# Kernel tuning notes

Hardware: AMD Instinct MI355X
Metric: run time of the kernel (lower is better)

Reference implementation:

```python
import math
import jax
import jax.numpy as jnp
from jax import lax
import numpy as np

D_MODEL = 1024
BATCH = 4
SEQ = 4096
DEPTH = 2

N_EVEN = (DEPTH + 1) // 2
N_ODD = DEPTH // 2
MIX_WIDTH = D_MODEL
D_FF = 4 * D_MODEL
DEEPNORM_ALPHA = (2.0 * DEPTH) ** 0.25
DEEPNORM_BETA = (8.0 * DEPTH) ** -0.25
LN_EPS = 1e-5
RMS_EPS = 1e-6

HY_DIM = MIX_WIDTH // 2
HY_ORDER = 2
HY_SHORT = 3
HY_EMB = 33
HY_BANDS = (HY_EMB - 1) // 2
HY_FILT_HID = 64
HY_DECAY_TARGET = 1e-2
HY_FAST_DECAY_PCT = 0.3
HY_SLOW_DECAY_PCT = 1.5

GDN_HEADS = 4
GDN_DK = 128
GDN_DV = (MIX_WIDTH - HY_DIM) // GDN_HEADS
GDN_CONV = 5
GDN_CHUNK = 64

HG_HEADS = 4
HG_DK = 128
HG_DV = 128
HG_CHUNK = 64

RW_HEADS = 8
RW_HD = 64
RW_DIM = RW_HEADS * RW_HD
RW_W_LORA = 64
RW_A_LORA = 64
RW_G_LORA = 128
RW_GN_EPS = 64e-5

EVEN_SPLITS = (3 * HY_DIM, GDN_HEADS * GDN_DK, GDN_HEADS * GDN_DK, GDN_HEADS * GDN_DV,
               GDN_HEADS * GDN_DV, 2 * GDN_HEADS, GDN_HEADS)
EVEN_IN = sum(EVEN_SPLITS)
RW_SPLITS = (RW_DIM, RW_DIM, RW_DIM, RW_W_LORA, RW_A_LORA, RW_G_LORA)
RW_IN = sum(RW_SPLITS)
ODD_SPLITS = (HG_HEADS * HG_DK, 2 * HG_HEADS * HG_DK, HG_HEADS * HG_DV, HG_HEADS * HG_DV, RW_IN)
ODD_IN = sum(ODD_SPLITS)


def split_cols(y, sizes):
    return jnp.split(y, [int(s) for s in np.cumsum(sizes)[:-1]], axis=-1)


def layer_norm(x, g, b):
    xf = x.astype(jnp.float32)
    xc = xf - jnp.mean(xf, -1, keepdims=True)
    var = jnp.mean(xc * xc, -1, keepdims=True)
    return (xc * lax.rsqrt(var + LN_EPS) * g + b).astype(x.dtype)


def rms_norm(x, g):
    return x * lax.rsqrt(jnp.mean(x * x, -1, keepdims=True) + RMS_EPS) * g


def l2_normalize(x):
    return x * lax.rsqrt(jnp.sum(x * x, -1, keepdims=True) + 1e-6)


def centred_dwconv(u, w):
    width = w.shape[0]
    return lax.conv_general_dilated(u, w[:, None, :].astype(u.dtype), (1,), [(width // 2, width // 2)],
                                    dimension_numbers=('NWC', 'WIO', 'NWC'),
                                    feature_group_count=u.shape[-1])


def to_chunks(a, chunk):
    z, b, t, h = a.shape[:4]
    a = a.reshape((z, b, t // chunk, chunk, h) + a.shape[4:])
    return jnp.swapaxes(a, 3, 4)


def from_chunks(a):
    a = jnp.swapaxes(a, 3, 4)
    z, b, n, c, h = a.shape[:5]
    return a.reshape((z, b, n * c, h) + a.shape[5:])


def both_directions(a):
    return jnp.stack([a, jnp.flip(a, 1)], 0)


def merge_directions(o):
    return o[0] + jnp.flip(o[1], 1)


def hyena_filters(seq_len, w1, b1, w2, b2, w3, b3, w4, freq):
    pos = jnp.arange(seq_len, dtype=jnp.float32)[:, None]
    t = pos / max(seq_len - 1, 1)
    bands = jnp.linspace(1e-4, HY_BANDS - 1, HY_BANDS, dtype=jnp.float32)[None, :]
    ang = bands * (2.0 * math.pi / seq_len) * pos
    z = jnp.concatenate([t, jnp.cos(ang), -jnp.sin(ang)], -1)
    h = jnp.sin(freq * (z @ w1 + b1))
    h = jnp.sin(freq * (h @ w2 + b2))
    h = jnp.sin(freq * (h @ w3 + b3))
    h = (h @ w4).reshape(seq_len, HY_ORDER, 2, HY_DIM)
    max_decay = math.log(HY_DECAY_TARGET) / HY_FAST_DECAY_PCT
    min_decay = math.log(HY_DECAY_TARGET) / HY_SLOW_DECAY_PCT
    deltas = jnp.abs(jnp.linspace(min_decay, max_decay, HY_DIM, dtype=jnp.float32))
    window = jnp.exp(-t * deltas)
    return h * window[:, None, None, :]


def hyena_long_conv(u, h_fwd, h_bwd, skip):
    seq_len = u.shape[1]
    h_two = jnp.concatenate([h_fwd.at[0].add(h_bwd[0]), jnp.zeros_like(h_fwd[:1]), h_bwd[:0:-1]], axis=0)
    u_f = jnp.fft.rfft(u, n=2 * seq_len, axis=1)
    h_f = jnp.fft.rfft(h_two, n=2 * seq_len, axis=0)
    y = jnp.fft.irfft(u_f * h_f[None], n=2 * seq_len, axis=1)[:, :seq_len]
    return y + u * skip


def hyena_mixer(u, conv_w, conv_b, filt, skip):
    u = centred_dwconv(u, conv_w) + conv_b
    x1, x2, v = jnp.split(u, 3, axis=-1)
    z = v
    for o, gate in enumerate((x1, x2)):
        z = gate * hyena_long_conv(z, filt[:, o, 0], filt[:, o, 1], skip[o])
    return z


def gated_delta_chunked(q, k, v, beta, log_g):
    c = GDN_CHUNK
    q, k, v = (to_chunks(a, c) for a in (q, k, v))
    beta, log_g = (to_chunks(a, c) for a in (beta, log_g))
    dv = v.shape[-1]
    gam = jnp.cumsum(log_g, axis=-1)
    causal = jnp.tril(jnp.ones((c, c), dtype=bool))
    strict = jnp.tril(jnp.ones((c, c), dtype=bool), -1)
    decay = jnp.exp(jnp.where(causal, gam[..., :, None] - gam[..., None, :], -jnp.inf))
    kk = jnp.einsum('zbnhtd,zbnhsd->zbnhts', k, k)
    a_mat = jnp.where(strict, kk * decay * beta[..., :, None], 0.0)
    rhs = jnp.concatenate([v * beta[..., None], k * (beta * jnp.exp(gam))[..., None]], -1)
    sol = lax.linalg.triangular_solve(a_mat + jnp.eye(c, dtype=a_mat.dtype), rhs,
                                      left_side=True, lower=True, unit_diagonal=True)
    u, w = sol[..., :dv], sol[..., dv:]
    attn = jnp.einsum('zbnhtd,zbnhsd->zbnhts', q, k) * decay
    q_dec = q * jnp.exp(gam)[..., None]
    g_last = gam[..., -1]
    k_dec = k * jnp.exp(g_last[..., None] - gam)[..., None]

    def step(state, inp):
        q_c, a_c, u_c, w_c, k_c, g_c = inp
        v_new = u_c - jnp.einsum('zbhcd,zbhde->zbhce', w_c, state)
        out = jnp.einsum('zbhcd,zbhde->zbhce', q_c, state) + jnp.einsum('zbhts,zbhse->zbhte', a_c, v_new)
        state = state * jnp.exp(g_c)[..., None, None] + jnp.einsum('zbhcd,zbhce->zbhde', k_c, v_new)
        return state, out

    xs = tuple(jnp.moveaxis(a, 2, 0) for a in (q_dec, attn, u, w, k_dec, g_last))
    z, b, _, h, _, dk = q.shape
    state0 = jnp.zeros((z, b, h, dk, dv), q.dtype)
    _, out = lax.scan(step, state0, xs)
    return from_chunks(jnp.moveaxis(out, 0, 2))


def gdn_mixer(q, k, v, zgate, a, b, conv_w, a_log, dt_bias, norm_w):
    bsz, seq = q.shape[:2]
    qkv = jax.nn.silu(centred_dwconv(jnp.concatenate([q, k, v], -1), conv_w))
    q, k, v = split_cols(qkv, (GDN_HEADS * GDN_DK, GDN_HEADS * GDN_DK, GDN_HEADS * GDN_DV))
    q = l2_normalize(q.reshape(bsz, seq, GDN_HEADS, GDN_DK)) * GDN_DK ** -0.5
    k = l2_normalize(k.reshape(bsz, seq, GDN_HEADS, GDN_DK))
    v = v.reshape(bsz, seq, GDN_HEADS, GDN_DV)
    beta = jax.nn.sigmoid(b)
    log_g = -jnp.exp(a_log) * jax.nn.softplus(a.reshape(bsz, seq, 2, GDN_HEADS) + dt_bias)
    log_g = jnp.stack([log_g[:, :, 0], jnp.flip(log_g[:, :, 1], 1)], 0)
    o = gated_delta_chunked(both_directions(q), both_directions(k), both_directions(v),
                            both_directions(beta), log_g)
    o = merge_directions(o)
    o = rms_norm(o, norm_w) * jax.nn.silu(zgate.reshape(bsz, seq, GDN_HEADS, GDN_DV))
    return o.reshape(bsz, seq, GDN_HEADS * GDN_DV)


def hgrn2_chunked(q, k, v, log_f):
    c = HG_CHUNK
    q, k, v, log_f = (to_chunks(a, c) for a in (q, k, v, log_f))
    gam = jnp.cumsum(log_f, axis=-2)
    causal = jnp.tril(jnp.ones((c, c), dtype=bool))[..., None]

    def step(state, inp):
        q_c, k_c, v_c, g_c = inp
        inter = jnp.einsum('zbhcd,zbhde->zbhce', q_c * jnp.exp(g_c), state)
        dec = jnp.exp(jnp.where(causal, g_c[..., :, None, :] - g_c[..., None, :, :], -jnp.inf))
        attn = jnp.einsum('zbhtd,zbhsd,zbhtsd->zbhts', q_c, k_c, dec)
        out = inter + jnp.einsum('zbhts,zbhse->zbhte', attn, v_c)
        g_last = g_c[..., -1:, :]
        state = (state * jnp.exp(g_last)[..., 0, :, None]
                 + jnp.einsum('zbhcd,zbhce->zbhde', k_c * jnp.exp(g_last - g_c), v_c))
        return state, out

    xs = tuple(jnp.moveaxis(a, 2, 0) for a in (q, k, v, gam))
    z, b, _, h, _, dk = q.shape
    state0 = jnp.zeros((z, b, h, dk, v.shape[-1]), q.dtype)
    _, out = lax.scan(step, state0, xs)
    return from_chunks(jnp.moveaxis(out, 0, 2))


def hgrn2_mixer(q, f, i, g, lower_bound, norm_w):
    bsz, seq = q.shape[:2]

    def heads(a, d):
        return a.reshape(bsz, seq, HG_HEADS, d)

    q = heads(jax.nn.silu(q), HG_DK)
    fg = lower_bound + (1.0 - lower_bound) * jax.nn.sigmoid(f.reshape(bsz, seq, 2, HG_HEADS * HG_DK))
    fg = fg.reshape(bsz, seq, 2, HG_HEADS, HG_DK)
    fz = jnp.stack([fg[:, :, 0], jnp.flip(fg[:, :, 1], 1)], 0)
    o = hgrn2_chunked(both_directions(q), 1.0 - fz, both_directions(heads(i, HG_DV)), jnp.log(fz))
    o = merge_directions(o)
    o = rms_norm(o, norm_w) * jax.nn.silu(heads(g, HG_DV))
    return o.reshape(bsz, seq, HG_HEADS * HG_DV)


def rwkv7_mixer(u, mu, w0, w2, a0, a2, g2, k_k, k_a, r_k, lnx_w, lnx_b):
    bsz, seq = u.shape[:2]
    prev = jnp.pad(u, ((0, 0), (1, 0), (0, 0)))[:, :-1]
    nxt = jnp.pad(u, ((0, 0), (0, 1), (0, 0)))[:, 1:]
    u = u + mu[0] * (prev - u) + mu[1] * (nxt - u)
    r, k, v, w_lo, a_lo, g_lo = split_cols(u, RW_SPLITS)
    w_raw = w0[:, None, None, :] + jnp.einsum('btr,zrc->zbtc', jnp.tanh(w_lo), w2)
    log_w = -jnp.exp(-jax.nn.softplus(-w_raw) - 0.5)
    a = jax.nn.sigmoid(a0 + a_lo @ a2)
    g = jax.nn.sigmoid(g_lo) @ g2

    def heads(t):
        return t.reshape(t.shape[:-1] + (RW_HEADS, RW_HD))
# ... rest of the reference not shown
```

## Files before the change

kernel.hip:

```cpp
#include <hip/hip_runtime.h>
#include <hip/hip_cooperative_groups.h>
#include <cstdio>
namespace cg = cooperative_groups;
namespace pg8 {
#define PG8_LAS __attribute__((address_space(3)))
typedef unsigned short bf16_t;
typedef short bf16x8 __attribute__((ext_vector_type(8)));
typedef float f32x4 __attribute__((ext_vector_type(4)));
typedef unsigned u32x4 __attribute__((ext_vector_type(4)));
constexpr int BM = 256, BK = 64, HALF = 128, HTB = HALF * BK * 2  , STAGE_BYTES = 8 * HTB, NXCD = 8, WGM = 8;

__host__ __device__ __forceinline__ int lds_byte(int r, int c) { const int st = (r >> 4) * 2 + (c >> 5), rr = r & 15, cc = c & 31, ob = rr * 64 + cc * 2; return st * 1024 + (ob ^ (((ob >> 9) & 1) << 5)); }
__host__ __device__ __forceinline__ void stage_rc(int b, int& R, int& C) { const int st = b / 1024, sb = b % 1024, swz = sb ^ (((sb >> 9) & 1) << 5); R = (st >> 1) * 16 + swz / 64; C = (st & 1) * 32 + (swz % 64) / 2; }
__host__ __device__ __forceinline__ int perm32(int rho) { const int n = rho >> 4, i = rho & 15; return 8 * (i >> 2) + 4 * n + (i & 3); }

struct Unit { int pm, pn; };
struct Gemm { const bf16_t* A; const bf16_t* Bt; int M, N, K; };

struct StaticOrder {
    int nM, nN, nwg, G, c;
    __host__ __device__ void init(int M, int N, int G_, int c_) { nM = M / BM; nN = N / BM; nwg = nM * nN; G = G_; c = c_; }
    __host__ __device__ bool next(int i, Unit& u) const {
        const long L = (long)i * G + c; if (L >= nwg) return false;
        int wgid = (int)L; { const int q = nwg / NXCD, r = nwg % NXCD, xcd = wgid % NXCD, off = wgid / NXCD; wgid = (xcd < r ? xcd * (q + 1) : r * (q + 1) + (xcd - r) * q) + off; }
// ... 521 lines not shown
#pragma unroll
        for (int i = 0; i < 4; ++i) { v[i] = *(const float4*)(TMP + (size_t)row * 1024 + i * 256 + lane * 4); sm += (v[i].x + v[i].y) + (v[i].z + v[i].w); }
        const float mean = wave_sum(sm) * (1.f / 1024.f); float sq = 0.f;
#pragma unroll
        for (int i = 0; i < 4; ++i) { v[i].x -= mean; v[i].y -= mean; v[i].z -= mean; v[i].w -= mean; sq += (v[i].x * v[i].x + v[i].y * v[i].y) + (v[i].z * v[i].z + v[i].w * v[i].w); }
        const float r = rsqrtf(wave_sum(sq) * (1.f / 1024.f) + 1e-5f);
#pragma unroll
        for (int i = 0; i < 4; ++i) { const int col = i * 256 + lane * 4; const float4 gg = *(const float4*)(g + col), bb = *(const float4*)(bt + col);
            const float y0 = v[i].x * r * gg.x + bb.x, y1 = v[i].y * r * gg.y + bb.y, y2 = v[i].z * r * gg.z + bb.z, y3 = v[i].w * r * gg.w + bb.w;
            if (FINAL) *(float4*)(outf + (size_t)row * 1024 + col) = make_float4(y0, y1, y2, y3);
            else { uint2 o; o.x = cvt_pk_bf16(y0, y1); o.y = cvt_pk_bf16(y2, y3); *(uint2*)(XB + (size_t)row * 1024 + col) = o; } }
    }
}

__device__ __forceinline__ float rw_shift(const bf16_t* P1, const float* mu, int tk, int t, int idx) {
    const bf16_t* q = P1 + (size_t)tk * 4352 + 2560 + idx;
    const float u = bf1(q[0]), pv = t > 0 ? bf1(q[-4352]) : 0.f, nx = t < 4095 ? bf1(q[4352]) : 0.f;
    return u + mu[idx] * (pv - u) + mu[1792 + idx] * (nx - u); }

__device__ __forceinline__ void phase_rw_lora(const Params& p, float* lds, int tid, int bid, int nb) {
    const bf16_t* P1 = (const bf16_t*)(p.ws + OFF_P); const float* mu = p.in[21];
    bf16_t* DW0 = (bf16_t*)((unsigned char*)p.out + DO_DW0); bf16_t* DW1 = (bf16_t*)((unsigned char*)p.out + DO_DW1); bf16_t* AA = (bf16_t*)(p.ws + OFF_AA);
    const float* w2 = p.in[23]; const float* a2 = p.in[25];
    float* tw = lds; float* al = lds + 1024;
    for (int it = bid; it < 1024; it += nb) {
#pragma unroll
        for (int k = 0; k < 2; ++k) { const int idx = tid + 512 * k, tt = idx >> 6, c = idx & 63, tk = it * 16 + tt, t = tk & 4095;
            tw[c * 16 + tt] = tanhf(rw_shift(P1, mu, tk, t, 1536 + c)); al[c * 16 + tt] = rw_shift(P1, mu, tk, t, 1600 + c); }
        __syncthreads();
        float a0[16], a1[16], aa[16];
#pragma unroll
        for (int i = 0; i < 16; ++i) { a0[i] = 0.f; a1[i] = 0.f; aa[i] = 0.f; }
#pragma unroll 2
        for (int r = 0; r < 64; ++r) { const float x0 = w2[r * 512 + tid], x1 = w2[32768 + r * 512 + tid], xa = a2[r * 512 + tid];
#pragma unroll
            for (int i4 = 0; i4 < 4; ++i4) { const float4 tv = *(const float4*)(tw + r * 16 + i4 * 4), av = *(const float4*)(al + r * 16 + i4 * 4);
                a0[i4 * 4 + 0] += tv.x * x0; a0[i4 * 4 + 1] += tv.y * x0; a0[i4 * 4 + 2] += tv.z * x0; a0[i4 * 4 + 3] += tv.w * x0;
                a1[i4 * 4 + 0] += tv.x * x1; a1[i4 * 4 + 1] += tv.y * x1; a1[i4 * 4 + 2] += tv.z * x1; a1[i4 * 4 + 3] += tv.w * x1;
                aa[i4 * 4 + 0] += av.x * xa; aa[i4 * 4 + 1] += av.y * xa; aa[i4 * 4 + 2] += av.z * xa; aa[i4 * 4 + 3] += av.w * xa; } }
#pragma unroll
        for (int i = 0; i < 16; ++i) { const size_t o = (size_t)(it * 16 + i) * 512 + tid; DW0[o] = f2bf(a0[i]); DW1[o] = f2bf(a1[i]); AA[o] = f2bf(aa[i]); }
        __syncthreads();
    }
}

#define SCAN_TOK(sg) (b * 4096 + (dir ? 4095 - (sg) : (sg)))
#define SCAN_FLUSH(tile_, bsel_, colbase_) { const int stp = tid >> 4, pr = tid & 15; const int tk = SCAN_TOK((tile_) * 16 + stp); \
        *(unsigned*)(OUT + (size_t)tk * 1024 + (colbase_) + pr * 2) = cvt_pk_bf16(ot[(((bsel_) * 16 + stp) * 32 + pr * 2) * 8], ot[(((bsel_) * 16 + stp) * 32 + pr * 2 + 1) * 8]); }

__device__ __forceinline__ void gdn_scan(const Params& p, int item, float* lds, int tid) {
    const int dir = item >> 6, b = (item >> 4) & 3, h = (item >> 2) & 3, sl = item & 3;
    float* kq = lds; float* vv = lds + 8448; float* sc = vv + 1024; float* ot = sc + 64;
    const bf16_t* QK = (const bf16_t*)(p.ws + OFF_QKVP); const float* SC = (const float*)(p.ws + OFF_SC);
    bf16_t* OUT = dir ? (bf16_t*)((unsigned char*)p.out + DO_OB) : (bf16_t*)(p.ws + OFF_MIX);
    if (tid >= 256) {
        const int lt = tid - 256, st = lt >> 4, pp = lt & 15;
        uint4 aq, ak, av = make_uint4(0, 0, 0, 0), bq = av, bk = av, bv = av; float4 as = make_float4(0.f, 0.f, 0.f, 0.f), bs = as;
#define GL(tile, q_, k_, v_, s_) { const int tk_ = SCAN_TOK((tile) * 16 + st); const bf16_t* row_ = QK + (size_t)tk_ * 1536 + h * 128; \
            q_ = *(const uint4*)(row_ + pp * 8); k_ = *(const uint4*)(row_ + 512 + pp * 8); \
            if (pp < 4) v_ = *(const uint4*)(row_ + 1024 + sl * 32 + pp * 8); \
            if (pp == 4) s_ = *(const float4*)(SC + ((size_t)tk_ * 4 + h) * 4); }
#define GS(buf, q_, k_, v_, s_) { const int el_ = pp * 8, o_ = ((buf) * 16 + st) * 264 + el_ + ((el_ >> 6) << 2); unpack8(k_, kq + o_); unpack8(q_, kq + o_ + 132); \
            if (pp < 4) unpack8(v_, vv + ((buf) * 16 + st) * 32 + pp * 8); \
            if (pp == 4) { sc[((buf) * 16 + st) * 2] = s_.x; sc[((buf) * 16 + st) * 2 + 1] = dir ? s_.z : s_.y; } }
        GL(0, aq, ak, av, as); GS(0, aq, ak, av, as); GL(1, aq, ak, av, as);
        __syncthreads();
        for (int tile = 0; tile < 256; ++tile) {
            if (tile + 2 < 256) GL(tile + 2, bq, bk, bv, bs);
            if (tile + 1 < 256) GS((tile + 1) & 1, aq, ak, av, as);
            aq = bq; ak = bk; av = bv; as = bs;
            __syncthreads();
        }
#undef GL
#undef GS
    } else {
        __builtin_amdgcn_s_setprio(3);
        const int e = tid >> 3, j = tid & 7;
        f32x2_t s2[8];
#pragma unroll
        for (int i = 0; i < 8; ++i) s2[i] = (f32x2_t){0.f, 0.f};
        __syncthreads();
        for (int tile = 0; tile < 256; ++tile) {
            const int buf = tile & 1;
            if (tile > 0) SCAN_FLUSH(tile - 1, buf ^ 1, 512 + h * 128 + sl * 32);
            float oreg[16];
            f32x2_t kb[2][8], qb[2][8]; float vb[2], bb[2], gb[2];
#define GDN_LDSTEP(step_, sl_) { const float* kp = kq + (buf * 16 + (step_)) * 264 + j * 16 + ((j >> 2) << 2); \
                _Pragma("unroll") for (int i = 0; i < 4; ++i) { const float4 kv = *(const float4*)(kp + 4 * i), qv = *(const float4*)(kp + 132 + 4 * i); \
                    kb[sl_][2 * i] = (f32x2_t){kv.x, kv.y}; kb[sl_][2 * i + 1] = (f32x2_t){kv.z, kv.w}; qb[sl_][2 * i] = (f32x2_t){qv.x, qv.y}; qb[sl_][2 * i + 1] = (f32x2_t){qv.z, qv.w}; } \
                vb[sl_] = vv[(buf * 16 + (step_)) * 32 + e]; bb[sl_] = sc[(buf * 16 + (step_)) * 2]; gb[sl_] = sc[(buf * 16 + (step_)) * 2 + 1]; }
            GDN_LDSTEP(0, 0);
#pragma unroll
            for (int step = 0; step < 16; ++step) {
                const int cs = step & 1;
                if (step < 15) GDN_LDSTEP(step + 1, cs ^ 1);
                asm volatile("" ::: "memory");
                const float ve = vb[cs], beta = bb[cs], g = gb[cs];
                f32x2_t a0 = kb[cs][0] * s2[0], a1 = kb[cs][1] * s2[1];
                a0 = fma2(kb[cs][2], s2[2], a0); a1 = fma2(kb[cs][3], s2[3], a1); a0 = fma2(kb[cs][4], s2[4], a0); a1 = fma2(kb[cs][5], s2[5], a1); a0 = fma2(kb[cs][6], s2[6], a0); a1 = fma2(kb[cs][7], s2[7], a1);
                a0 = a0 + a1;
                const float ks = rowsum8(a0.x + a0.y);
                const float tmp = beta * (ve - g * ks);
                const f32x2_t g2 = (f32x2_t){g, g}, t2 = (f32x2_t){tmp, tmp};
#pragma unroll
                for (int i = 0; i < 8; ++i) s2[i] = fma2(s2[i], g2, kb[cs][i] * t2);
                f32x2_t b0 = qb[cs][0] * s2[0], b1 = qb[cs][1] * s2[1];
                b0 = fma2(qb[cs][2], s2[2], b0); b1 = fma2(qb[cs][3], s2[3], b1); b0 = fma2(qb[cs][4], s2[4], b0); b1 = fma2(qb[cs][5], s2[5], b1); b0 = fma2(qb[cs][6], s2[6], b0); b1 = fma2(qb[cs][7], s2[7], b1);
                b0 = b0 + b1;
                oreg[step] = rowsum8(b0.x + b0.y);
            }
#undef GDN_LDSTEP
#pragma unroll
            for (int step = 0; step < 16; ++step) ot[((buf * 16 + step) * 32 + e) * 8 + j] = oreg[step];
            __syncthreads();
        }
        SCAN_FLUSH(255, 1, 512 + h * 128 + sl * 32);
        __builtin_amdgcn_s_setprio(0);
    }
    __syncthreads();
}

__device__ __forceinline__ void hgrn_scan(const Params& p, int item, float* lds, int tid) {
    const int dir = item >> 6, b = (item >> 4) & 3, h = (item >> 2) & 3, sl = item & 3;
    float* kq = lds; float* vv = lds + 8448; float* ot = vv + 1024;
    const bf16_t* P1 = (const bf16_t*)(p.ws + OFF_P);
    bf16_t* OUT = dir ? (bf16_t*)((unsigned char*)p.out + DO_OB) : (bf16_t*)(p.ws + OFF_MIX);
    if (tid >= 256) {
        const int lt = tid - 256, st = lt >> 4, pp = lt & 15;
        float lb[8];
        { const int cb = h * 128 + pp * 8;
#pragma unroll
          for (int i = 0; i < 8; ++i) lb[i] = sigm(p.in[19][512 + cb + i] - p.in[19][cb + i]); }
        uint4 aq, af, av = make_uint4(0, 0, 0, 0), bq = av, bf_ = av, bv = av;
#define HL(tile, q_, f_, v_) { const int tk_ = SCAN_TOK((tile) * 16 + st); const bf16_t* row_ = P1 + (size_t)tk_ * 4352 + h * 128; \
            q_ = *(const uint4*)(row_ + pp * 8); f_ = *(const uint4*)(row_ + 512 + dir * 512 + pp * 8); \
            if (pp < 4) v_ = *(const uint4*)(row_ + 1536 + sl * 32 + pp * 8); }
#define HS(buf, q_, f_, v_) { float t8[8], u8[8]; \
            t8[0] = bflo(q_.x); t8[1] = bfhi(q_.x); t8[2] = bflo(q_.y); t8[3] = bfhi(q_.y); t8[4] = bflo(q_.z); t8[5] = bfhi(q_.z); t8[6] = bflo(q_.w); t8[7] = bfhi(q_.w); \
            u8[0] = bflo(f_.x); u8[1] = bfhi(f_.x); u8[2] = bflo(f_.y); u8[3] = bfhi(f_.y); u8[4] = bflo(f_.z); u8[5] = bfhi(f_.z); u8[6] = bflo(f_.w); u8[7] = bfhi(f_.w); \
            _Pragma("unroll") for (int i = 0; i < 8; ++i) { t8[i] = silu(t8[i]); u8[i] = lb[i] + (1.f - lb[i]) * sigm(u8[i]); } \
            const int el_ = pp * 8; float* d_ = kq + ((buf) * 16 + st) * 264 + el_ + ((el_ >> 6) << 2); \
            *(float4*)d_ = make_float4(u8[0], u8[1], u8[2], u8[3]); *(float4*)(d_ + 4) = make_float4(u8[4], u8[5], u8[6], u8[7]); \
            *(float4*)(d_ + 132) = make_float4(t8[0], t8[1], t8[2], t8[3]); *(float4*)(d_ + 136) = make_float4(t8[4], t8[5], t8[6], t8[7]); \
            if (pp < 4) unpack8(v_, vv + ((buf) * 16 + st) * 32 + pp * 8); }
        uint4 cq = av, cf = av, cv = av;
        HL(0, aq, af, av); HS(0, aq, af, av); HL(1, aq, af, av); HL(2, bq, bf_, bv);
        __syncthreads();
        for (int tile = 0; tile < 256; ++tile) {
            if (tile + 3 < 256) HL(tile + 3, cq, cf, cv);
            if (tile + 1 < 256) HS((tile + 1) & 1, aq, af, av);
            aq = bq; af = bf_; av = bv; bq = cq; bf_ = cf; bv = cv;
            __syncthreads();
        }
#undef HL
#undef HS
    } else {
        __builtin_amdgcn_s_setprio(3);
        const int e = tid >> 3, j = tid & 7;
        f32x2_t s2[8];
#pragma unroll
        for (int i = 0; i < 8; ++i) s2[i] = (f32x2_t){0.f, 0.f};
        __syncthreads();
        for (int tile = 0; tile < 256; ++tile) {
            const int buf = tile & 1;
            if (tile > 0) SCAN_FLUSH(tile - 1, buf ^ 1, h * 128 + sl * 32);
            float oreg[16];
            f32x2_t fb[3][8], qb[3][8]; float vb[3];
#define HG_LDSTEP(step_, sl_) { const float* kp = kq + (buf * 16 + (step_)) * 264 + j * 16 + ((j >> 2) << 2); \
                _Pragma("unroll") for (int i = 0; i < 4; ++i) { const float4 kv = *(const float4*)(kp + 4 * i), qv = *(const float4*)(kp + 132 + 4 * i); \
                    fb[sl_][2 * i] = (f32x2_t){kv.x, kv.y}; fb[sl_][2 * i + 1] = (f32x2_t){kv.z, kv.w}; qb[sl_][2 * i] = (f32x2_t){qv.x, qv.y}; qb[sl_][2 * i + 1] = (f32x2_t){qv.z, qv.w}; } \
                vb[sl_] = vv[(buf * 16 + (step_)) * 32 + e]; }
            HG_LDSTEP(0, 0); HG_LDSTEP(1, 1);
#pragma unroll
            for (int step = 0; step < 16; ++step) {
                const int cs = step % 3;
                if (step < 14) HG_LDSTEP(step + 2, (step + 2) % 3);
                asm volatile("" ::: "memory");
                const f32x2_t v2 = (f32x2_t){vb[cs], vb[cs]};
#pragma unroll
                for (int i = 0; i < 8; ++i) s2[i] = fma2(fb[cs][i], s2[i] - v2, v2);
                f32x2_t b0 = qb[cs][0] * s2[0], b1 = qb[cs][1] * s2[1];
                b0 = fma2(qb[cs][2], s2[2], b0); b1 = fma2(qb[cs][3], s2[3], b1); b0 = fma2(qb[cs][4], s2[4], b0); b1 = fma2(qb[cs][5], s2[5], b1); b0 = fma2(qb[cs][6], s2[6], b0); b1 = fma2(qb[cs][7], s2[7], b1);
                b0 = b0 + b1;
                oreg[step] = rowsum8(b0.x + b0.y);
            }
#undef HG_LDSTEP
#pragma unroll
            for (int step = 0; step < 16; ++step) ot[((buf * 16 + step) * 32 + e) * 8 + j] = oreg[step];
            __syncthreads();
        }
        SCAN_FLUSH(255, 1, h * 128 + sl * 32);
        __builtin_amdgcn_s_setprio(0);
    }
    __syncthreads();
}

__device__ __forceinline__ void rwkv_scan(const Params& p, int item, float* lds, int tid) {
    const int dir = item >> 6, b = (item >> 4) & 3, hh = (item >> 1) & 7, half = item & 1;
    float* tl = lds;
    float* ot = lds + 2 * 16 * 384;
    const bf16_t* P1 = (const bf16_t*)(p.ws + OFF_P);
    bf16_t* OUT = dir ? (bf16_t*)((unsigned char*)p.out + DO_OB) : (bf16_t*)(p.ws + OFF_MIX);
    if (tid >= 256) {
        const bf16_t* DW = (const bf16_t*)((unsigned char*)p.out + (dir ? DO_DW1 : DO_DW0)); const bf16_t* AA = (const bf16_t*)(p.ws + OFF_AA);
        const int lt = tid - 256, st = lt >> 4, cq = lt & 15, ch = hh * 64 + cq * 4;
        const float* mu = p.in[21];
        float m0[3][4], m1[3][4], a0c[4], w0c[4], kkc[4], kac[4];
#pragma unroll
        for (int q = 0; q < 4; ++q) {
#pragma unroll
            for (int s3 = 0; s3 < 3; ++s3) { m0[s3][q] = mu[s3 * 512 + ch + q]; m1[s3][q] = mu[1792 + s3 * 512 + ch + q]; }
            a0c[q] = p.in[24][ch + q]; w0c[q] = p.in[22][dir * 512 + ch + q]; kkc[q] = p.in[27][ch + q]; kac[q] = p.in[28][ch + q]; }
        uint2 au[3][3], bu[3][3], adw, ada, bdw, bda;
#define RL(tile, u_, dw_, da_) { const int tk_ = SCAN_TOK((tile) * 16 + st), t_ = tk_ & 4095; const bf16_t* row_ = P1 + (size_t)tk_ * 4352 + 2560 + ch; \
            const int po_ = t_ > 0 ? -4352 : 0, no_ = t_ < 4095 ? 4352 : 0; \
            _Pragma("unroll") for (int s3 = 0; s3 < 3; ++s3) { u_[1][s3] = *(const uint2*)(row_ + s3 * 512); u_[0][s3] = *(const uint2*)(row_ + po_ + s3 * 512); u_[2][s3] = *(const uint2*)(row_ + no_ + s3 * 512); \
                if (t_ == 0) u_[0][s3] = make_uint2(0u, 0u); if (t_ == 4095) u_[2][s3] = make_uint2(0u, 0u); } \
            dw_ = *(const uint2*)(DW + (size_t)tk_ * 512 + ch); da_ = *(const uint2*)(AA + (size_t)tk_ * 512 + ch); }
#define RS(buf, u_, dw_, da_) { float us[3][4], pv[4], nx[4], cu[4]; \
            _Pragma("unroll") for (int s3 = 0; s3 < 3; ++s3) { \
                cu[0] = bflo(u_[1][s3].x); cu[1] = bfhi(u_[1][s3].x); cu[2] = bflo(u_[1][s3].y); cu[3] = bfhi(u_[1][s3].y); \
                pv[0] = bflo(u_[0][s3].x); pv[1] = bfhi(u_[0][s3].x); pv[2] = bflo(u_[0][s3].y); pv[3] = bfhi(u_[0][s3].y); \
                nx[0] = bflo(u_[2][s3].x); nx[1] = bfhi(u_[2][s3].x); nx[2] = bflo(u_[2][s3].y); nx[3] = bfhi(u_[2][s3].y); \
                _Pragma("unroll") for (int q = 0; q < 4; ++q) us[s3][q] = cu[q] + m0[s3][q] * (pv[q] - cu[q]) + m1[s3][q] * (nx[q] - cu[q]); } \
            float dwv[4], dav[4], av[4], dc[4], kr[4]; \
            dwv[0] = bflo(dw_.x); dwv[1] = bfhi(dw_.x); dwv[2] = bflo(dw_.y); dwv[3] = bfhi(dw_.y); dav[0] = bflo(da_.x); dav[1] = bfhi(da_.x); dav[2] = bflo(da_.y); dav[3] = bfhi(da_.y); \
            float ss = 0.f; \
            _Pragma("unroll") for (int q = 0; q < 4; ++q) { av[q] = sigm(a0c[q] + dav[q]); dc[q] = __expf(-0.6065306597126334f * sigm(w0c[q] + dwv[q])); kr[q] = us[1][q] * kkc[q]; ss += kr[q] * kr[q]; } \
            ss = rowsum16(ss); const float rn = rsqrtf(ss + 1e-6f); \
            float* d_ = tl + ((buf) * 16 + st) * 384 + cq * 4; \
            *(float4*)(d_) = make_float4(us[0][0], us[0][1], us[0][2], us[0][3]); *(float4*)(d_ + 64) = make_float4(dc[0], dc[1], dc[2], dc[3]); \
            *(float4*)(d_ + 128) = make_float4(us[1][0] * (1.f + (av[0] - 1.f) * kac[0]), us[1][1] * (1.f + (av[1] - 1.f) * kac[1]), us[1][2] * (1.f + (av[2] - 1.f) * kac[2]), us[1][3] * (1.f + (av[3] - 1.f) * kac[3])); \
            *(float4*)(d_ + 192) = make_float4(kr[0] * rn, kr[1] * rn, kr[2] * rn, kr[3] * rn); *(float4*)(d_ + 256) = make_float4(kr[0] * rn * av[0], kr[1] * rn * av[1], kr[2] * rn * av[2], kr[3] * rn * av[3]); \
            *(float4*)(d_ + 320) = make_float4(us[2][0], us[2][1], us[2][2], us[2][3]); }
        RL(0, au, adw, ada); RS(0, au, adw, ada); RL(1, au, adw, ada);
        __syncthreads();
        for (int tile = 0; tile < 256; ++tile) {
            if (tile + 2 < 256) RL(tile + 2, bu, bdw, bda);
            if (tile + 1 < 256) RS((tile + 1) & 1, au, adw, ada);
#pragma unroll
            for (int a = 0; a < 3; ++a)
#pragma unroll
                for (int c = 0; c < 3; ++c) au[a][c] = bu[a][c];
            adw = bdw; ada = bda;
            __syncthreads();
        }
#undef RL
#undef RS
    } else {
        __builtin_amdgcn_s_setprio(3);
        const int e = tid >> 3, j = tid & 7, vrow = half * 32 + e;
        f32x2_t s2[4];
#pragma unroll
        for (int i = 0; i < 4; ++i) s2[i] = (f32x2_t){0.f, 0.f};
        __syncthreads();
        for (int tile = 0; tile < 256; ++tile) {
            const int buf = tile & 1;
            if (tile > 0) SCAN_FLUSH(tile - 1, buf ^ 1, 512 + hh * 64 + half * 32);
            float oreg[16];
            f32x2_t rb[3][4], wb[3][4], kb[3][4], kkb[3][4], kab[3][4]; float vb[3];
#define RW_LDSTEP(step_, sl_) { const float* bp = tl + (buf * 16 + (step_)) * 384 + j * 8; \
                _Pragma("unroll") for (int i = 0; i < 2; ++i) { const float4 rv = *(const float4*)(bp + 4 * i), wv = *(const float4*)(bp + 64 + 4 * i), kv = *(const float4*)(bp + 128 + 4 * i), kkv = *(const float4*)(bp + 192 + 4 * i), kav = *(const float4*)(bp + 256 + 4 * i); \
                    rb[sl_][2 * i] = (f32x2_t){rv.x, rv.y}; rb[sl_][2 * i + 1] = (f32x2_t){rv.z, rv.w}; wb[sl_][2 * i] = (f32x2_t){wv.x, wv.y}; wb[sl_][2 * i + 1] = (f32x2_t){wv.z, wv.w}; \
                    kb[sl_][2 * i] = (f32x2_t){kv.x, kv.y}; kb[sl_][2 * i + 1] = (f32x2_t){kv.z, kv.w}; kkb[sl_][2 * i] = (f32x2_t){kkv.x, kkv.y}; kkb[sl_][2 * i + 1] = (f32x2_t){kkv.z, kkv.w}; \
                    kab[sl_][2 * i] = (f32x2_t){kav.x, kav.y}; kab[sl_][2 * i + 1] = (f32x2_t){kav.z, kav.w}; } \
                vb[sl_] = tl[(buf * 16 + (step_)) * 384 + 320 + vrow]; }
            RW_LDSTEP(0, 0); RW_LDSTEP(1, 1);
#pragma unroll
            for (int step = 0; step < 16; ++step) {
                const int cs = step % 3;
                if (step < 14) RW_LDSTEP(step + 2, (step + 2) % 3);
                asm volatile("" ::: "memory");
                f32x2_t a0 = kkb[cs][0] * s2[0], a1 = kkb[cs][1] * s2[1]; a0 = fma2(kkb[cs][2], s2[2], a0); a1 = fma2(kkb[cs][3], s2[3], a1); a0 = a0 + a1;
                const float sa = rowsum8(a0.x + a0.y);
                const f32x2_t nsa = (f32x2_t){-sa, -sa}, v2 = (f32x2_t){vb[cs], vb[cs]};
#pragma unroll
                for (int i = 0; i < 4; ++i) s2[i] = fma2(v2, kb[cs][i], fma2(nsa, kab[cs][i], s2[i] * wb[cs][i]));
                f32x2_t b0 = rb[cs][0] * s2[0], b1 = rb[cs][1] * s2[1]; b0 = fma2(rb[cs][2], s2[2], b0); b1 = fma2(rb[cs][3], s2[3], b1); b0 = b0 + b1;
                oreg[step] = rowsum8(b0.x + b0.y);
            }
#undef RW_LDSTEP
#pragma unroll
            for (int step = 0; step < 16; ++step) ot[((buf * 16 + step) * 32 + e) * 8 + j] = oreg[step];
            __syncthreads();
        }
        SCAN_FLUSH(255, 1, 512 + hh * 64 + half * 32);
        __builtin_amdgcn_s_setprio(0);
    }
    __syncthreads();
}
#undef SCAN_TOK
#undef SCAN_FLUSH

__device__ __forceinline__ void phase_post1(const Params& p, float* lds, int tid, int bid, int nb) {
    const int wave = tid >> 6, lane = tid & 63;
    bf16_t* MIX = (bf16_t*)(p.ws + OFF_MIX); const bf16_t* OB = (const bf16_t*)((unsigned char*)p.out + DO_OB); const bf16_t* P1 = (const bf16_t*)(p.ws + OFF_P);
    { const float* nw = p.in[20]; float nw8[8];
#pragma unroll
      for (int i = 0; i < 8; ++i) nw8[i] = nw[(lane & 15) * 8 + i];
#pragma unroll 2
      for (int tk = bid * 8 + wave; tk < 16384; tk += nb * 8) { const size_t o = (size_t)tk * 1024 + lane * 8;
          gate_norm_token(MIX + o, OB + o, P1 + (size_t)tk * 4352 + 2048 + lane * 8, nw8); } }
    { const float* mu = p.in[21]; const float* g2 = p.in[26]; const bf16_t* AA = (const bf16_t*)(p.ws + OFF_AA);
      const int ch = tid; float* sg = lds;
      const float a0 = p.in[24][ch], kac = p.in[28][ch], rk = p.in[29][ch], lw = p.in[30][ch], lbv = p.in[31][ch];
      const float m0r = mu[ch], m0k = mu[512 + ch], m0v = mu[1024 + ch], m1r = mu[1792 + ch], m1k = mu[1792 + 512 + ch], m1v = mu[1792 + 1024 + ch];
      for (int it = bid; it < 1024; it += nb) {
#pragma unroll
          for (int k = 0; k < 4; ++k) { const int idx = tid + 512 * k, tt = idx >> 7, r = idx & 127, tk = it * 16 + tt; sg[r * 16 + tt] = sigm(rw_shift(P1, mu, tk, tk & 4095, 1664 + r)); }
          __syncthreads();
          float acc[16];
#pragma unroll
          for (int i = 0; i < 16; ++i) acc[i] = 0.f;
#pragma unroll 4
          for (int r = 0; r < 128; ++r) { const float gv = g2[r * 512 + ch];
#pragma unroll
              for (int i4 = 0; i4 < 4; ++i4) { const float4 sv = *(const float4*)(sg + r * 16 + i4 * 4);
                  acc[i4 * 4 + 0] += sv.x * gv; acc[i4 * 4 + 1] += sv.y * gv; acc[i4 * 4 + 2] += sv.z * gv; acc[i4 * 4 + 3] += sv.w * gv; } }
#pragma unroll
          for (int i = 0; i < 16; ++i) { const int tk = it * 16 + i, t = tk & 4095;
              const bf16_t* q = P1 + (size_t)tk * 4352 + 2560 + ch;
              const bool hp = t > 0, hn = t < 4095; const int po = hp ? -4352 : 0, no = hn ? 4352 : 0;
              const float fr = bf1(q[0]), fk = bf1(q[512]), fv = bf1(q[1024]);
              const float pr_ = bf1(q[po]), pk_ = bf1(q[po + 512]), pv_ = bf1(q[po + 1024]), nr_ = bf1(q[no]), nk_ = bf1(q[no + 512]), nv_ = bf1(q[no + 1024]);
              const float rs = fr + m0r * ((hp ? pr_ : 0.f) - fr) + m1r * ((hn ? nr_ : 0.f) - fr);
              const float ks = fk + m0k * ((hp ? pk_ : 0.f) - fk) + m1k * ((hn ? nk_ : 0.f) - fk);
              const float vs = fv + m0v * ((hp ? pv_ : 0.f) - fv) + m1v * ((hn ? nv_ : 0.f) - fv);
              const float av = sigm(a0 + bf1(AA[(size_t)tk * 512 + ch])); const float kp = ks * (1.f + (av - 1.f) * kac);
              const size_t o = (size_t)tk * 1024 + 512 + ch;
              const float y = bf1(MIX[o]) + bf1(OB[o]);
              float d0 = rs * kp * rk, d1 = y;
#pragma unroll
              for (int sh = 32; sh >= 1; sh >>= 1) { d0 += __shfl_xor(d0, sh); d1 += __shfl_xor(d1, sh); }
              const float yc = y - d1 * (1.f / 64.f); const float var = wave_sum(yc * yc) * (1.f / 64.f);
              const float yn = yc * rsqrtf(var + 64e-5f) * lw + lbv;
              MIX[o] = f2bf((yn + d0 * vs) * acc[i]);
              if ((i & 3) == 3) __builtin_amdgcn_sched_barrier(0); }
          __syncthreads();
      } }
}


__global__ void __launch_bounds__(512, 2) hybrid_fwd(Params p) {
    extern __shared__ __attribute__((aligned(16))) unsigned char shm[];
    cg::grid_group grid = cg::this_grid();
    const int tid = threadIdx.x, bid = blockIdx.x, nb = gridDim.x;
    float* lds = (float*)shm; unsigned char* ws = p.ws;
    bf16_t* XB = (bf16_t*)(ws + OFF_XB); bf16_t* MIX = (bf16_t*)(ws + OFF_MIX); bf16_t* Pb = (bf16_t*)(ws + OFF_P); float* TMPP = (float*)(ws + OFF_P);
    const float* lng = p.in[33]; const float* lnb = p.in[34];

    volatile LAS unsigned* xst = (volatile LAS unsigned*)(shm + 131072 + 1024);
    if (tid < 4) xst[tid] = 0u;
    __syncthreads();
    const XcdBarrier xb = xcd_barrier_post((unsigned*)(ws + OFF_BAR), xst);
    phase_prep(p, lds, tid, bid, nb);
    xcd_barrier(xb);
    { EpiBf<0> e1; e1.O = (bf16_t*)(ws + OFF_PH); e1.ldc = 16384; run_gemm(shm, (const bf16_t*)(ws + OFF_EV_IN), XB, 1536, 16384, 1024, e1, bid);
      EpiBf<0> e2; e2.O = (bf16_t*)(ws + OFF_PG); e2.ldc = 2304; run_gemm(shm, XB, (const bf16_t*)(ws + OFF_EV_IN) + (size_t)1536 * 1024, 16384, 2304, 1024, e2, (bid + (nb >> 1)) % nb); }
    xcd_barrier(xb);
    phase_gdn_prep(p, tid, bid, nb);
    xcd_barrier(xb);
    if (bid < 128) gdn_scan(p, bid, lds, tid);
    else { for (int c = bid - 128; c < 512; c += nb - 128) hyena_channel(p, c, bid - 128, lds, tid);
           prep_weights_a(p, lds, tid, bid - 128, nb - 128); }
    grid.sync();
    phase_post0(p, lds, tid, bid, nb);
    xcd_barrier(xb);
    { EpiRes<false> e; e.C = TMPP; e.res = p.in[0]; run_gemm(shm, MIX, (const bf16_t*)(ws + OFF_EV_OUT), 16384, 1024, 1024, e, bid); }
    xcd_barrier(xb);
    phase_ln<false>(TMPP, lng, lnb, XB, nullptr, tid, bid, nb);
    xcd_barrier(xb);
    { EpiBf<1> e; e.O = Pb; e.ldc = 4096; run_gemm(shm, XB, (const bf16_t*)(ws + OFF_W1_0), 16384, 4096, 1024, e, bid); }
    xcd_barrier(xb);
    { EpiRes<true> e; e.C = p.out; e.res = XB; run_gemm(shm, Pb, (const bf16_t*)(ws + OFF_W2_0), 16384, 1024, 4096, e, bid); }
    xcd_barrier(xb);
    phase_ln<false>(p.out, lng + 1024, lnb + 1024, XB, nullptr, tid, bid, nb);
    xcd_barrier(xb);
    { EpiBf<0> e; e.O = Pb; e.ldc = 4352; run_gemm(shm, XB, (const bf16_t*)(ws + OFF_OD_IN), 16384, 4352, 1024, e, bid); }
    xcd_barrier(xb);
    phase_rw_lora(p, lds, tid, bid, nb);
    xcd_barrier(xb);
    if (bid < 128) { hgrn_scan(p, bid, lds, tid); prep_weights_b(p, lds, tid, bid, 128); }
    else for (int it = bid - 128; it < 128; it += nb - 128) rwkv_scan(p, it, lds, tid);
    xcd_barrier(xb);
    phase_post1(p, lds, tid, bid, nb);
    xcd_barrier(xb);
    { EpiRes<true> e; e.C = TMPP; e.res = XB; run_gemm(shm, MIX, (const bf16_t*)(ws + OFF_OD_OUT), 16384, 1024, 1024, e, bid); }
    xcd_barrier(xb);
    phase_ln<false>(TMPP, lng + 2048, lnb + 2048, XB, nullptr, tid, bid, nb);
    xcd_barrier(xb);
    { EpiBf<1> e; e.O = Pb; e.ldc = 4096; run_gemm(shm, XB, (const bf16_t*)(ws + OFF_W1_1), 16384, 4096, 1024, e, bid); }
    xcd_barrier(xb);
    { EpiRes<true> e; e.C = p.out; e.res = XB; run_gemm(shm, Pb, (const bf16_t*)(ws + OFF_W2_1), 16384, 1024, 4096, e, bid); }
    xcd_barrier(xb);
    phase_ln<true>(p.out, lng + 3072, lnb + 3072, nullptr, p.out, tid, bid, nb);
}

extern "C" void kernel_launch(void* const* d_in, const int* in_sizes, int n_in, void* d_out, int out_size, void* d_ws, size_t ws_size, hipStream_t stream) {
    static int grid_blocks = 0;
    if (!grid_blocks) {
        int dev = 0, cus = 0, per_cu = 0;
        hipGetDevice(&dev);
        hipDeviceGetAttribute(&cus, hipDeviceAttributeMultiprocessorCount, dev);
        hipFuncSetAttribute((const void*)hybrid_fwd, hipFuncAttributeMaxDynamicSharedMemorySize, LDS_BYTES);
        hipOccupancyMaxActiveBlocksPerMultiprocessor(&per_cu, (const void*)hybrid_fwd, 512, LDS_BYTES);
        if (per_cu < 1) { fprintf(stderr, "kernel_launch: occupancy query says %d blocks per CU\n", per_cu); per_cu = 1; }
        grid_blocks = cus * per_cu;
        if (n_in != 37 || ws_size < 254 * MBy) fprintf(stderr, "kernel_launch: unexpected n_in %d / ws_size %zu\n", n_in, ws_size);
    }
    hipMemsetAsync((unsigned char*)d_ws + OFF_BAR, 0, XCD_BAR_WORDS * sizeof(unsigned), stream);
    Params p{};
    for (int i = 0; i < 37; ++i) p.in[i] = (const float*)d_in[i];
    p.out = (float*)d_out; p.ws = (unsigned char*)d_ws;
    void* args[] = {&p};
    hipError_t e = hipLaunchCooperativeKernel((const void*)hybrid_fwd, dim3(grid_blocks), dim3(512), args, LDS_BYTES, stream);
    if (e != hipSuccess) fprintf(stderr, "cooperative launch failed: %s (grid %d)\n", hipGetErrorString(e), grid_blocks);
}
```

Baseline: 2.725 ms.

## Remap RWKV post-processing to one token per wave with 8-channel vector loads

The RWKV output epilogue used to assign one channel per thread and loop over 16 tokens, doing scalar bf16 loads and full 64-lane shuffle reductions per token. It now stages the gate accumulators in LDS and remaps the work so each wave handles one token. Each lane covers 8 contiguous channels with 128-bit loads and stores, and reductions are done over 8-lane groups (rowsum8). This should cut global memory transactions and shuffle work, at the cost of an extra LDS round-trip, an extra barrier, and more per-thread parameter registers.

```diff
diff --git a/kernel.hip b/kernel.hip
--- a/kernel.hip
+++ b/kernel.hip
@@ -847,40 +847,62 @@
       for (int tk = bid * 8 + wave; tk < 16384; tk += nb * 8) { const size_t o = (size_t)tk * 1024 + lane * 8;
           gate_norm_token(MIX + o, OB + o, P1 + (size_t)tk * 4352 + 2048 + lane * 8, nw8); } }
     { const float* mu = p.in[21]; const float* g2 = p.in[26]; const bf16_t* AA = (const bf16_t*)(p.ws + OFF_AA);
-      const int ch = tid; float* sg = lds;
-      const float a0 = p.in[24][ch], kac = p.in[28][ch], rk = p.in[29][ch], lw = p.in[30][ch], lbv = p.in[31][ch];
-      const float m0r = mu[ch], m0k = mu[512 + ch], m0v = mu[1024 + ch], m1r = mu[1792 + ch], m1k = mu[1792 + 512 + ch], m1v = mu[1792 + 1024 + ch];
+      float* sg = lds; float* gl = lds + 2048;
+      const int cb = lane * 8;
+      float m0[3][8], m1[3][8], a0v[8], kav[8], rkv[8], lwv[8], lbv[8];
+#pragma unroll
+      for (int i = 0; i < 8; ++i) {
+#pragma unroll
+          for (int s3 = 0; s3 < 3; ++s3) { m0[s3][i] = mu[s3 * 512 + cb + i]; m1[s3][i] = mu[1792 + s3 * 512 + cb + i]; }
+          a0v[i] = p.in[24][cb + i]; kav[i] = p.in[28][cb + i]; rkv[i] = p.in[29][cb + i]; lwv[i] = p.in[30][cb + i]; lbv[i] = p.in[31][cb + i]; }
       for (int it = bid; it < 1024; it += nb) {
 #pragma unroll
           for (int k = 0; k < 4; ++k) { const int idx = tid + 512 * k, tt = idx >> 7, r = idx & 127, tk = it * 16 + tt; sg[r * 16 + tt] = sigm(rw_shift(P1, mu, tk, tk & 4095, 1664 + r)); }
           __syncthreads();
-          float acc[16];
-#pragma unroll
-          for (int i = 0; i < 16; ++i) acc[i] = 0.f;
+          { float acc[16];
+#pragma unroll
+            for (int i = 0; i < 16; ++i) acc[i] = 0.f;
 #pragma unroll 4
-          for (int r = 0; r < 128; ++r) { const float gv = g2[r * 512 + ch];
-#pragma unroll
-              for (int i4 = 0; i4 < 4; ++i4) { const float4 sv = *(const float4*)(sg + r * 16 + i4 * 4);
-                  acc[i4 * 4 + 0] += sv.x * gv; acc[i4 * 4 + 1] += sv.y * gv; acc[i4 * 4 + 2] += sv.z * gv; acc[i4 * 4 + 3] += sv.w * gv; } }
-#pragma unroll
-          for (int i = 0; i < 16; ++i) { const int tk = it * 16 + i, t = tk & 4095;
-              const bf16_t* q = P1 + (size_t)tk * 4352 + 2560 + ch;
-              const bool hp = t > 0, hn = t < 4095; const int po = hp ? -4352 : 0, no = hn ? 4352 : 0;
-              const float fr = bf1(q[0]), fk = bf1(q[512]), fv = bf1(q[1024]);
-              const float pr_ = bf1(q[po]), pk_ = bf1(q[po + 512]), pv_ = bf1(q[po + 1024]), nr_ = bf1(q[no]), nk_ = bf1(q[no + 512]), nv_ = bf1(q[no + 1024]);
-              const float rs = fr + m0r * ((hp ? pr_ : 0.f) - fr) + m1r * ((hn ? nr_ : 0.f) - fr);
-              const float ks = fk + m0k * ((hp ? pk_ : 0.f) - fk) + m1k * ((hn ? nk_ : 0.f) - fk);
-              const float vs = fv + m0v * ((hp ? pv_ : 0.f) - fv) + m1v * ((hn ? nv_ : 0.f) - fv);
-              const float av = sigm(a0 + bf1(AA[(size_t)tk * 512 + ch])); const float kp = ks * (1.f + (av - 1.f) * kac);
-              const size_t o = (size_t)tk * 1024 + 512 + ch;
-              const float y = bf1(MIX[o]) + bf1(OB[o]);
-              float d0 = rs * kp * rk, d1 = y;
-#pragma unroll
-              for (int sh = 32; sh >= 1; sh >>= 1) { d0 += __shfl_xor(d0, sh); d1 += __shfl_xor(d1, sh); }
-              const float yc = y - d1 * (1.f / 64.f); const float var = wave_sum(yc * yc) * (1.f / 64.f);
-              const float yn = yc * rsqrtf(var + 64e-5f) * lw + lbv;
-              MIX[o] = f2bf((yn + d0 * vs) * acc[i]);
-              if ((i & 3) == 3) __builtin_amdgcn_sched_barrier(0); }
+            for (int r = 0; r < 128; ++r) { const float gv = g2[r * 512 + tid];
+#pragma unroll
+                for (int i4 = 0; i4 < 4; ++i4) { const float4 sv = *(const float4*)(sg + r * 16 + i4 * 4);
+                    acc[i4 * 4 + 0] += sv.x * gv; acc[i4 * 4 + 1] += sv.y * gv; acc[i4 * 4 + 2] += sv.z * gv; acc[i4 * 4 + 3] += sv.w * gv; } }
+#pragma unroll
+            for (int i = 0; i < 16; ++i) gl[i * 512 + tid] = acc[i]; }
+          __syncthreads();
+#pragma unroll 1
+          for (int ps = 0; ps < 2; ++ps) { const int tt = wave + 8 * ps, tk = it * 16 + tt, t = tk & 4095;
+              const bf16_t* row = P1 + (size_t)tk * 4352 + 2560 + cb; const bool hp = t > 0, hn = t < 4095; const int po = hp ? -4352 : 0, no = hn ? 4352 : 0;
+              float us[3][8];
+#pragma unroll
+              for (int s3 = 0; s3 < 3; ++s3) { const uint4 c4 = *(const uint4*)(row + s3 * 512), p4 = *(const uint4*)(row + po + s3 * 512), n4 = *(const uint4*)(row + no + s3 * 512);
+                  const unsigned cw[4] = {c4.x, c4.y, c4.z, c4.w}, pw[4] = {p4.x, p4.y, p4.z, p4.w}, nw_[4] = {n4.x, n4.y, n4.z, n4.w};
+#pragma unroll
+                  for (int q = 0; q < 4; ++q) { const float c0 = bflo(cw[q]), c1 = bfhi(cw[q]);
+                      const float p0 = hp ? bflo(pw[q]) : 0.f, p1 = hp ? bfhi(pw[q]) : 0.f, n0_ = hn ? bflo(nw_[q]) : 0.f, n1_ = hn ? bfhi(nw_[q]) : 0.f;
+                      us[s3][2 * q] = c0 + m0[s3][2 * q] * (p0 - c0) + m1[s3][2 * q] * (n0_ - c0);
+                      us[s3][2 * q + 1] = c1 + m0[s3][2 * q + 1] * (p1 - c1) + m1[s3][2 * q + 1] * (n1_ - c1); } }
+              const uint4 a4 = *(const uint4*)(AA + (size_t)tk * 512 + cb); const unsigned aw[4] = {a4.x, a4.y, a4.z, a4.w};
+              const size_t o = (size_t)tk * 1024 + 512 + cb;
+              const uint4 f4 = *(const uint4*)(MIX + o), b4 = *(const uint4*)(OB + o); const unsigned fw[4] = {f4.x, f4.y, f4.z, f4.w}, bw[4] = {b4.x, b4.y, b4.z, b4.w};
+              float y[8]; float d0 = 0.f, d1 = 0.f;
+#pragma unroll
+              for (int q = 0; q < 4; ++q) {
+                  const float av0 = sigm(a0v[2 * q] + bflo(aw[q])), av1 = sigm(a0v[2 * q + 1] + bfhi(aw[q]));
+                  const float kp0 = us[1][2 * q] * (1.f + (av0 - 1.f) * kav[2 * q]), kp1 = us[1][2 * q + 1] * (1.f + (av1 - 1.f) * kav[2 * q + 1]);
+                  d0 += us[0][2 * q] * kp0 * rkv[2 * q] + us[0][2 * q + 1] * kp1 * rkv[2 * q + 1];
+                  y[2 * q] = bflo(fw[q]) + bflo(bw[q]); y[2 * q + 1] = bfhi(fw[q]) + bfhi(bw[q]); d1 += y[2 * q] + y[2 * q + 1]; }
+              d0 = rowsum8(d0); d1 = rowsum8(d1);
+              const float mean = d1 * (1.f / 64.f); float vs_ = 0.f;
+#pragma unroll
+              for (int i = 0; i < 8; ++i) { y[i] -= mean; vs_ += y[i] * y[i]; }
+              const float rstd = rsqrtf(rowsum8(vs_) * (1.f / 64.f) + 64e-5f);
+              const float4 g0 = *(const float4*)(gl + tt * 512 + cb), g1 = *(const float4*)(gl + tt * 512 + cb + 4); const float gg[8] = {g0.x, g0.y, g0.z, g0.w, g1.x, g1.y, g1.z, g1.w};
+              float ov[8];
+#pragma unroll
+              for (int i = 0; i < 8; ++i) ov[i] = (y[i] * rstd * lwv[i] + lbv[i] + d0 * us[2][i]) * gg[i];
+              uint4 w; w.x = cvt_pk_bf16(ov[0], ov[1]); w.y = cvt_pk_bf16(ov[2], ov[3]); w.z = cvt_pk_bf16(ov[4], ov[5]); w.w = cvt_pk_bf16(ov[6], ov[7]);
+              *(uint4*)(MIX + o) = w; }
           __syncthreads();
       } }
 }
```

New measurement: 2.681 ms. No clear change (-1.6%).
